# Kernel optimization log

Measured on AMD Instinct MI355X. Metric: run time of the kernel, lower is better.

The kernel has to match this reference:

```python
import math
import jax, jax.numpy as jnp
from jax import lax
import numpy as np

D_MODEL = 1024
BATCH = 32
SEQ = 256
DEPTH = 4
DEC_BATCH = 8
DEC_SEQ = 4096
PAST_LEN = 512

GRID_W = 64
W_HY = 512
HY_ORDER = 2
HY_BANDS = 8
HY_POS_FEAT = 1 + 2 * HY_BANDS
HY_FILT_HID = 64
HY_DECAY_TARGET = 1e-2
HY_FAST_PCT = 0.3
HY_SLOW_PCT = 1.5
ATT_HEADS = 8
ATT_KV_HEADS = 2
ATT_GROUP = ATT_HEADS // ATT_KV_HEADS
HEAD_DIM = 64
W_ATT = ATT_HEADS * HEAD_DIM
W_KV = ATT_KV_HEADS * HEAD_DIM
ATT_WINDOW = 128
BLOCK = 128
RET_HEADS = 8
RET_DIM = 64
W_RET = RET_HEADS * RET_DIM
RET_CHUNK = 128
ROPE_BASE = 10000.0
EPS = 1e-6
NEG = -1e30
N_BRANCH = 3
IN_SPLITS = (3 * W_HY, W_HY, W_ATT, W_KV, W_KV, W_ATT, W_RET, W_RET, W_RET, W_RET)
IN_DIM = sum(IN_SPLITS)


def rmsnorm(x, w):
    xf = x.astype(jnp.float32)
    return xf * lax.rsqrt(jnp.mean(xf * xf, axis=-1, keepdims=True) + EPS) * w.astype(jnp.float32)


def adaln(cond, w_mod, b_mod):
    mod = (jax.nn.silu(cond) @ w_mod + b_mod).astype(jnp.float32)
    shift, scale, gate = jnp.split(mod[:, None, :], 3, axis=-1)
    return shift, scale, gate


def axial_rope_tables(L):
    rows = L // GRID_W
    row = jnp.repeat(jnp.arange(rows), GRID_W).astype(jnp.float32)
    col = jnp.tile(jnp.arange(GRID_W), rows).astype(jnp.float32)
    quarter = HEAD_DIM // 4
    inv = ROPE_BASE ** (-jnp.arange(quarter, dtype=jnp.float32) / quarter)
    ang = jnp.concatenate([row[:, None] * inv, col[:, None] * inv], axis=-1)
    return jnp.cos(ang), jnp.sin(ang)


def apply_axial_rope(x, rope):
    cos, sin = rope
    q = HEAD_DIM // 4

    def rot(hx, c, s):
        h1, h2 = hx[..., :q], hx[..., q:]
        return jnp.concatenate([h1 * c - h2 * s, h1 * s + h2 * c], axis=-1)

    xf = x.astype(jnp.float32)
    xr = rot(xf[..., :2 * q], cos[:, None, :q], sin[:, None, :q])
    xc = rot(xf[..., 2 * q:], cos[:, None, q:], sin[:, None, q:])
    return jnp.concatenate([xr, xc], axis=-1)


def short_conv(u, w):
    L = u.shape[1]
    up = jnp.pad(u, ((0, 0), (1, 1), (0, 0)))
    return up[:, :L] * w[0] + up[:, 1:L + 1] * w[1] + up[:, 2:] * w[2]


def hyena_filters(L, w1, b1, freq, w2):
    t = jnp.linspace(0.0, 1.0, L, dtype=jnp.float32)[:, None]
    w = 2.0 * math.pi * jnp.arange(L, dtype=jnp.float32)[:, None] / L
    f = jnp.linspace(1e-4, HY_BANDS - 1, HY_BANDS, dtype=jnp.float32)[None, :]
    z = jnp.concatenate([t, jnp.cos(f * w), -jnp.sin(f * w)], axis=-1)
    hid = jnp.sin(freq.astype(jnp.float32) * (z @ w1.astype(jnp.float32) + b1.astype(jnp.float32)))
    h = (hid @ w2.astype(jnp.float32)).reshape(L, HY_ORDER, 2, W_HY)
    max_decay = math.log(HY_DECAY_TARGET) / HY_FAST_PCT
    min_decay = math.log(HY_DECAY_TARGET) / HY_SLOW_PCT
    deltas = jnp.linspace(min_decay, max_decay, W_HY, dtype=jnp.float32)
    window = jnp.exp(-t * jnp.abs(deltas))
    h = h * window[:, None, None, :]
    return h / jnp.sum(jnp.abs(h), axis=(0, 2), keepdims=True)


def fft_conv(u, h):
    L = u.shape[1]
    uf = jnp.fft.rfft(u, n=2 * L, axis=1)
    hf = jnp.fft.rfft(h, n=2 * L, axis=0)
    return jnp.fft.irfft(uf * hf[None], n=2 * L, axis=1)[:, :L]


def bidir_long_conv(u, h_fwd, h_bwd, skip):
    fwd = fft_conv(u, h_fwd)
    bwd = jnp.flip(fft_conv(jnp.flip(u, axis=1), h_bwd), axis=1)
    return fwd + bwd + u * skip.astype(jnp.float32)


def hyena_branch(u, conv_w, w1, b1, freq, w2, skip):
    L = u.shape[1]
    u = short_conv(u, conv_w).astype(jnp.float32)
    v, x1, x2 = jnp.split(u, 3, axis=-1)
    h = hyena_filters(L, w1, b1, freq, w2)
    z = x1 * bidir_long_conv(v, h[:, 0, 0], h[:, 0, 1], skip[0])
    z = x2 * bidir_long_conv(z, h[:, 1, 0], h[:, 1, 1], skip[1])
    return z


def sink_attend(q, k, v, bias, sink):
    s = jnp.einsum('bqhgd,bkhd->bhgqk', q.astype(jnp.float32), k.astype(jnp.float32)) * (HEAD_DIM ** -0.5)
    if bias is not None:
        s = s + bias
    sk = sink.astype(jnp.float32)[None, :, :, None, None]
    m = jnp.maximum(jnp.max(s, axis=-1, keepdims=True), sk)
    p = jnp.exp(s - m)
    denom = jnp.sum(p, axis=-1, keepdims=True) + jnp.exp(sk - m)
    return jnp.einsum('bhgqk,bkhd->bqhgd', p / denom, v.astype(jnp.float32))


def context_attention(q, k, v, sink):
    B, Lc = q.shape[:2]
    nb = Lc // BLOCK
    qb = q.reshape(B, nb, BLOCK, ATT_KV_HEADS, ATT_GROUP, HEAD_DIM).transpose(1, 0, 2, 3, 4, 5)
    out = lax.map(lambda qi: sink_attend(qi, k, v, None, sink), qb)
    return out.transpose(1, 0, 2, 3, 4, 5).reshape(B, Lc, W_ATT)


def latent_attention(q, k, v, k_ctx, v_ctx, sink):
    B, L = q.shape[:2]
    nb = L // BLOCK
    span = BLOCK + 2 * ATT_WINDOW
    q = q.astype(jnp.float32)
    kp = jnp.pad(k.astype(jnp.float32), ((0, 0), (ATT_WINDOW, ATT_WINDOW), (0, 0), (0, 0)))
    vp = jnp.pad(v.astype(jnp.float32), ((0, 0), (ATT_WINDOW, ATT_WINDOW), (0, 0), (0, 0)))
    kc = k_ctx.astype(jnp.float32)
    vc = v_ctx.astype(jnp.float32)
    rel = (jnp.arange(span)[None, :] - ATT_WINDOW) - jnp.arange(BLOCK)[:, None]
    band_ok = jnp.abs(rel) <= ATT_WINDOW
    ctx_bias = jnp.zeros((BLOCK, kc.shape[1]), jnp.float32)

    def blk(i):
        start = i * BLOCK
        qi = lax.dynamic_slice_in_dim(q, start, BLOCK, axis=1)
        ki = lax.dynamic_slice_in_dim(kp, start, span, axis=1)
        vi = lax.dynamic_slice_in_dim(vp, start, span, axis=1)
        key_abs = start - ATT_WINDOW + jnp.arange(span)
        ok = band_ok & ((key_abs >= 0) & (key_abs < L))[None, :]
        bias = jnp.concatenate([jnp.where(ok, 0.0, NEG).astype(jnp.float32), ctx_bias], axis=1)
        kk = jnp.concatenate([ki, kc], axis=1)
        vv = jnp.concatenate([vi, vc], axis=1)
        return sink_attend(qi, kk, vv, bias, sink)

    out = lax.map(blk, jnp.arange(nb))
    return out.transpose(1, 0, 2, 3, 4, 5).reshape(B, L, W_ATT)


def retention_scan(q, k, v, log_g, s0):
    B, L, H, D = q.shape
    C = RET_CHUNK
    nc = L // C

    def chunks(a):
        return a.reshape(B, nc, C, H, D).transpose(1, 0, 3, 2, 4)

    i = jnp.arange(C, dtype=jnp.float32)
    lg = log_g[:, None]
    diff = i[:, None] - i[None, :]
    dmat = jnp.where(diff >= 0, jnp.exp(lg[..., None] * jnp.maximum(diff, 0.0)), 0.0)
    q_dec = jnp.exp(lg * (i + 1.0))[..., None]
    k_dec = jnp.exp(lg * (C - 1.0 - i))[..., None]
    c_dec = jnp.exp(lg * float(C))[..., None]

    def step(s, xs):
        qc, kc, vc = xs
        inner = jnp.einsum('bhij,bhjd->bhid', jnp.einsum('bhid,bhjd->bhij', qc, kc) * dmat, vc)
        cross = jnp.einsum('bhid,bhde->bhie', qc * q_dec, s)
        s_new = c_dec * s + jnp.einsum('bhjd,bhje->bhde', kc * k_dec, vc)
        return s_new, inner + cross

    s_fin, o = lax.scan(step, s0.astype(jnp.float32), (chunks(q), chunks(k), chunks(v)))
    return o.transpose(1, 0, 3, 2, 4).reshape(B, L, H, D), s_fin


def retention_branch(q, k, v, theta, gn, s0, rope):
    B, L = q.shape[:2]
    q = q.reshape(B, L, RET_HEADS, RET_DIM).astype(jnp.float32)
    k = k.reshape(B, L, RET_HEADS, RET_DIM).astype(jnp.float32)
    v = v.reshape(B, L, RET_HEADS, RET_DIM).astype(jnp.float32)
    if rope is not None:
        q = apply_axial_rope(q, rope)
        k = apply_axial_rope(k, rope)
    k = k * (RET_DIM ** -0.5)
    lg = jax.nn.log_sigmoid(theta.astype(jnp.float32))
    o_f, s_f = retention_scan(q, k, v, lg[0], s0[:, 0])
    o_b, s_b = retention_scan(jnp.flip(q, 1), jnp.flip(k, 1), jnp.flip(v, 1), lg[1], s0[:, 1])
    o = o_f + jnp.flip(o_b, 1)
    o = o * lax.rsqrt(jnp.mean(o * o, axis=-1, keepdims=True) + EPS)
    o = o.reshape(B, L, W_RET) * gn.astype(jnp.float32)
    return o, jnp.stack([s_f, s_b], axis=1)


def mixer_layer(x, cond, p, rope, ctx):
    B, L, _ = x.shape
    shift, scale, gate = adaln(cond, p['w_mod'], p['b_mod'])
    h = (rmsnorm(x, p['norm_w']) * (1.0 + scale) + shift).astype(x.dtype)
    u = h @ p['w_in']
    idx = np.cumsum(IN_SPLITS)[:-1].tolist()
    hy_in, hy_g, qa, ka, va, ga, qr, kr, vr, gr = jnp.split(u, idx, axis=-1)

    ya = hyena_branch(hy_in, p['hy_conv'], p['hy_filt_w1'], p['hy_filt_b1'], p['hy_filt_freq'],
                      p['hy_filt_w2'], p['hy_skip']) * jax.nn.silu(hy_g.astype(jnp.float32))

    qa = qa.reshape(B, L, ATT_HEADS, HEAD_DIM)
    ka = ka.reshape(B, L, ATT_KV_HEADS, HEAD_DIM)
    va = va.reshape(B, L, ATT_KV_HEADS, HEAD_DIM)
    sink = p['attn_sink'].reshape(ATT_KV_HEADS, ATT_GROUP)
    if ctx is None:
        qg = qa.reshape(B, L, ATT_KV_HEADS, ATT_GROUP, HEAD_DIM)
        yb = context_attention(qg, ka, va, sink)
        s0 = jnp.zeros((B, 2, RET_HEADS, RET_DIM, RET_DIM), jnp.float32)
    else:
        k_ctx, v_ctx, s0 = ctx
        qg = apply_axial_rope(qa, rope).reshape(B, L, ATT_KV_HEADS, ATT_GROUP, HEAD_DIM)
        kg = apply_axial_rope(ka, rope)
        yb = latent_attention(qg, kg, va, k_ctx, v_ctx, sink)
    yb = yb * jax.nn.silu(ga.astype(jnp.float32))

    yc, s_fin = retention_branch(qr, kr, vr, p['ret_theta'], p['ret_gn'], s0, rope)
    yc = yc * jax.nn.silu(gr.astype(jnp.float32))

    g = jax.nn.sigmoid((h @ p['w_merge'] + p['b_merge']).astype(jnp.float32))
    g_a, g_b, g_c = jnp.split(g, N_BRANCH, axis=-1)
    merged = g_a * (ya @ p['w_branch_a']) + g_b * (yb @ p['w_branch_b']) + g_c * (yc @ p['w_branch_c'])
    out = merged @ p['w_out']
    x_new = (x.astype(jnp.float32) + gate * out).astype(x.dtype)
    return x_new, ka, va, s_fin


def setup_inputs(seed: int = 0) -> dict:
    key = jax.random.key(seed)
    ks = jax.random.split(key, 32)
    n = lambda i, shape: jax.random.normal(ks[i], shape, jnp.float32)
    D = D_MODEL
    gam = 1.0 - 2.0 ** (-5.0 - np.arange(RET_HEADS))
    theta0 = jnp.asarray(np.log(gam / (1.0 - gam)), jnp.float32)
    return {
# ... rest of the reference not shown
```

## Files before the change

### kernel.hip

```cpp
#include <hip/hip_runtime.h>
#include <hip/hip_cooperative_groups.h>
#include <cstdio>
namespace cg = cooperative_groups;

#define DI __device__ __forceinline__
typedef unsigned short bf16;
typedef __attribute__((ext_vector_type(8))) short bf16x8;
typedef __attribute__((ext_vector_type(4))) short bf16x4;
typedef __attribute__((ext_vector_type(16))) float f32x16;
typedef __attribute__((ext_vector_type(4))) unsigned u32x4;
typedef __attribute__((ext_vector_type(4))) float f32x4v;
#define MFMA(a, b, c) __builtin_amdgcn_mfma_f32_32x32x16_bf16((a), (b), (c), 0, 0, 0)

constexpr int DM = 1024;
constexpr int DEPTH = 4;
constexpr int T_CTX = 8192;
constexpr int T_ALL = 40960;
constexpr int TG = 24576;
constexpr int IN_DIM = 5376;
constexpr float LOG2E = 1.4426950408889634f;

constexpr size_t OFF_MODS = 0;
constexpr size_t OFF_FSUM = 458752;
constexpr size_t OFF_CTR = 491520;
// ... 436 lines not shown
      else if (nt == 20) { off = OFF_AK; pitch = 128; coloff = 0; rope = lat; cache = lat ? 0 : 1; }
      else if (nt == 21) { off = OFF_AV; pitch = 128; coloff = 0; cache = lat ? 0 : 2; }
      else if (nt < 26) { off = OFF_AG; pitch = 512; coloff = (nt - 22) * 128; }
      else if (nt < 30) { off = OFF_RQ; pitch = 512; coloff = (nt - 26) * 128; rope = lat; }
      else if (nt < 34) { off = OFF_RK; pitch = 512; coloff = (nt - 30) * 128; rope = lat; }
      else if (nt < 38) { off = OFF_RV; pitch = 512; coloff = (nt - 34) * 128; }
      else { off = OFF_RG; pitch = 512; coloff = (nt - 38) * 128; }
      bf16* dst = (bf16*)(p.ws + off);
      const float2* rt = (const float2*)(p.ws + OFF_ROPE);
#pragma unroll 2
      for (int it = 0; it < 8; ++it) {
        const int cid = tid + 512 * it, row = cid >> 4, cc = cid & 15;
        const float* sp = S + row * 132 + cc * 8;
        float v[8];
#pragma unroll
        for (int j = 0; j < 8; ++j) v[j] = sp[j];
        if (cache) {
          float* co = p.out + (cache == 1 ? OUT_CK : OUT_CV) + ((size_t)((tg0 >> 8) * 4 + layer) * 256 + row) * 128 + cc * 8;
          *(float4*)co = make_float4(v[0], v[1], v[2], v[3]);
          *(float4*)(co + 4) = make_float4(v[4], v[5], v[6], v[7]);
        }
        if (rope) {
          const int hd0 = (cc * 8) & 63, q = hd0 >> 4;
          const int tpos = (tg0 - T_CTX + row) & 4095;
          const float2* tb = rt + tpos * 32 + (q >> 1) * 16 + (hd0 & 15);
          const float* pp = sp + ((q & 1) ? -16 : 16);
          const float sg = (q & 1) ? 1.f : -1.f;
#pragma unroll
          for (int j = 0; j < 8; ++j) {
            const float2 cs = tb[j];
            v[j] = v[j] * cs.x + sg * pp[j] * cs.y;
          }
        }
        bf16x8 o;
#pragma unroll
        for (int j = 0; j < 8; ++j) o[j] = (short)f2bf(v[j]);
        *(bf16x8*)(dst + (size_t)(m0 + row) * pitch + coloff + cc * 8) = o;
      }
    }
  }
}

template <int NBT, int L>
DI void hyena_item(const Params& p, int layer, int var, int tlbase, int c, char* smem) {
  constexpr int NP = 32 / NBT, NT = (L / 8) / (32 * NP), UP = L + 8;
  bf16* U = (bf16*)smem;
  bf16* X1 = U + NBT * UP;
  bf16* X2 = X1 + NBT * UP;
  bf16* GR = X2 + NBT * UP;
  bf16* GR1 = GR + 2 * L + 8;
  const int tid = otid(), lane = tid & 63, wave = tid >> 6;
  const int n = lane & 31, hh = lane >> 5, b = n & (NBT - 1), pp = n / NBT;
  const bf16* hyT = (const bf16*)(p.ws + OFF_HYT);
  const float* fs = (const float*)(p.ws + OFF_FSUM) + (layer * 2 + var) * 1024;
  const float* gsrc = (const float*)(p.ws + (var == 0 ? OFF_GL : OFF_GC));
  __syncthreads();
#pragma unroll 1
  for (int part = 0; part < 3; ++part) {
    const bf16* src = hyT + ((size_t)(part * 512 + c)) * TG + tlbase;
    bf16* dstb = part == 0 ? U : part == 1 ? X1 : X2;
    const float w0 = p.hy_conv[(layer * 3 + 0) * 1536 + part * 512 + c];
    const float w1 = p.hy_conv[(layer * 3 + 1) * 1536 + part * 512 + c];
    const float w2 = p.hy_conv[(layer * 3 + 2) * 1536 + part * 512 + c];
#pragma unroll
    for (int it = 0; it < NBT * L / 8 / 512; ++it) {
      const int id = tid + 512 * it;
      const int bb = id / (L / 8), t8 = (id % (L / 8)) * 8;
      const bf16* s = src + bb * L + t8;
      const bf16x8 xv = *(const bf16x8*)s;
      float x[10];
      x[0] = t8 > 0 ? bf2f(s[-1]) : 0.f;
      x[9] = t8 + 8 < L ? bf2f(s[8]) : 0.f;
#pragma unroll
      for (int j = 0; j < 8; ++j) x[j + 1] = bf2f((bf16)xv[j]);
      bf16x8 o;
#pragma unroll
      for (int j = 0; j < 8; ++j) o[j] = (short)f2bf(w0 * x[j] + w1 * x[j + 1] + w2 * x[j + 2]);
      *(bf16x8*)(dstb + bb * UP + t8) = o;
    }
  }
  const int wbase = wave * (L / 8);
  const int dmin = -(wbase + (NT - 1) * 32 * NP + 32 * (NP - 1)), dmax = L - 16 - wbase;
  f32x16 acc[NT];
#pragma unroll 1
  for (int o = 0; o < 2; ++o) {
    {
      const float inv = 1.f / fs[o * 512 + c];
      const float* gs = gsrc + ((size_t)(o * 512 + c)) * (2 * L);
      const float skip = p.hy_skip[(layer * 2 + o) * 512 + c];
#pragma unroll 8
      for (int y = tid; y < 2 * L; y += 512) {
        float v = gs[y] * inv;
        if (y == L) v = (gs[L] + gs[0]) * inv + skip;
        if (y == 0) v = 0.f;
        const bf16 bv = f2bf(v);
        GR[y] = bv;
        if (y > 0) GR1[y - 1] = bv;
      }
      if (tid == 0) GR1[2 * L - 1] = 0;
    }
    __syncthreads();
#pragma unroll
    for (int q = 0; q < NT; ++q) acc[q] = zero16();
#pragma unroll 1
    for (int d = dmin; d <= dmax; d += 16) {
      const unsigned* gp = (const unsigned*)(((n & 1) ? GR1 - 1 : GR) + (L - n + d + 8 * hh));
      typedef __attribute__((ext_vector_type(4))) unsigned u4;
      u4 aw;
#pragma unroll
      for (int j = 0; j < 4; ++j) aw[j] = gp[j];
      const bf16x8 a = __builtin_bit_cast(bf16x8, aw);
#pragma unroll
      for (int q = 0; q < NT; ++q) {
        const int s0 = wbase + q * 32 * NP + 32 * pp + d;
        bf16x8 bb;
#pragma unroll
        for (int j = 0; j < 8; ++j) bb[j] = 0;
        if (s0 >= 0 && s0 <= L - 16) bb = *(const bf16x8*)(U + b * UP + s0 + 8 * hh);
        acc[q] = MFMA(a, bb, acc[q]);
      }
    }
    __syncthreads();
    if (o == 0) {
#pragma unroll
      for (int q = 0; q < NT; ++q)
#pragma unroll
        for (int i = 0; i < 16; ++i) {
          const int t = wbase + q * 32 * NP + 32 * pp + crow(i, hh);
          U[b * UP + t] = f2bf(bf2f(X1[b * UP + t]) * acc[q][i]);
        }
    } else {
      const bf16* gate = hyT + ((size_t)(3 * 512 + c)) * TG + tlbase;
#pragma unroll
      for (int q = 0; q < NT; ++q)
#pragma unroll
        for (int g4 = 0; g4 < 4; ++g4) {
          const int t = wbase + q * 32 * NP + 32 * pp + 8 * g4 + 4 * hh;
          const bf16x4 gv = *(const bf16x4*)(gate + b * L + t);
          bf16x4 ov;
#pragma unroll
          for (int j = 0; j < 4; ++j)
            ov[j] = (short)f2bf(bf2f(X2[b * UP + t + j]) * acc[q][4 * g4 + j] * siluf(bf2f((bf16)gv[j])));
          *(bf16x4*)(U + b * UP + t) = ov;
        }
      __syncthreads();
      bf16* yat = (bf16*)(p.ws + OFF_YA) + (size_t)c * TG + tlbase;
      for (int id = tid; id < NBT * L / 8; id += 512) {
        const int bb = id / (L / 8), t8 = (id % (L / 8)) * 8;
        *(bf16x8*)(yat + bb * L + t8) = *(const bf16x8*)(U + bb * UP + t8);
      }
    }
  }
}

DI void attn_item(const Params& p, int layer, bool lat, int tlbase, int bglob, int kvh, int qblk, char* smem) {
  bf16* Ks = (bf16*)smem;
  bf16* VT = Ks + 64 * 72;
  const int tid = otid(), lane = tid & 63, wave = tid >> 6;
  const int r = lane & 31, hh = lane >> 5;
  const int head = kvh * 4 + (wave >> 1);
  const int qi = qblk * 64 + (wave & 1) * 32 + r;
  const int tlq = tlbase + qi;
  const bf16* aq = (const bf16*)(p.ws + OFF_AQ);
  const bf16* ak = (const bf16*)(p.ws + OFF_AK);
  const bf16* av = (const bf16*)(p.ws + OFF_AV);
  bf16* ag = (bf16*)(p.ws + OFF_AG);
  bf16x8 bq[4];
#pragma unroll
  for (int ks = 0; ks < 4; ++ks) bq[ks] = *(const bf16x8*)(aq + (size_t)tlq * 512 + head * 64 + ks * 16 + hh * 8);
  const float sink2 = p.attn_sink[layer * 8 + head] * LOG2E;
  const float SC = 0.125f * LOG2E;
  float m = sink2, lsum = 0.f;
  f32x16 O[2];
  O[0] = zero16();
  O[1] = zero16();
  const int t_lo = lat ? (2 - qblk > 0 ? 2 - qblk : 0) : 0;
  const int t_hi = lat ? (65 - qblk < 4 ? 65 - qblk : 4) : 3;
  const int nw = t_hi - t_lo + 1;
  const int ntot = lat ? nw + 8 : nw;
  const int lj = tid >> 3, lkc = (tid & 7) * 8;
  u32x4 pr0, pr1, pr2, pr3;
  pr2 = u32x4{0, 0, 0, 0};
  pr3 = u32x4{0, 0, 0, 0};
  {
    const int kp = lat ? qblk * 64 - 128 + t_lo * 64 : 0;
    const size_t o = (size_t)(tlbase + kp + lj) * 128 + kvh * 64 + lkc;
    pr0 = *(const u32x4*)(ak + o);
    pr1 = *(const u32x4*)(av + o);
  }
#pragma unroll 1
  for (int n = 0; n < ntot; ++n) {
    const bool from_cache = lat && n >= nw;
    const bool window = lat && n < nw;
    const int kpos0 = from_cache ? (n - nw) * 64 : (lat ? qblk * 64 - 128 + (t_lo + n) * 64 : n * 64);
    lds_barrier();
    {
      bf16x8 kv, vv;
      if (from_cache) {
        const f32x4v k0 = __builtin_bit_cast(f32x4v, pr0), k1 = __builtin_bit_cast(f32x4v, pr1);
        const f32x4v v0 = __builtin_bit_cast(f32x4v, pr2), v1 = __builtin_bit_cast(f32x4v, pr3);
#pragma unroll
        for (int e = 0; e < 4; ++e) {
          kv[e] = (short)f2bf(k0[e]);
          kv[4 + e] = (short)f2bf(k1[e]);
          vv[e] = (short)f2bf(v0[e]);
          vv[4 + e] = (short)f2bf(v1[e]);
        }
      } else {
        kv = __builtin_bit_cast(bf16x8, pr0);
        vv = __builtin_bit_cast(bf16x8, pr1);
      }
      *(bf16x8*)(Ks + lj * 72 + lkc) = kv;
#pragma unroll
      for (int jj = 0; jj < 8; ++jj) VT[(lkc + jj) * 68 + lj] = (bf16)vv[jj];
    }
    lds_barrier();
    {
      const int nn = n + 1 < ntot ? n + 1 : n;
      if (lat && nn >= nw) {
        const size_t o = ((((size_t)bglob * 4 + layer) * 512 + (nn - nw) * 64 + lj) * 2 + kvh) * 64 + lkc;
        pr0 = *(const u32x4*)(p.cache_k + o);
        pr1 = *(const u32x4*)(p.cache_k + o + 4);
        pr2 = *(const u32x4*)(p.cache_v + o);
        pr3 = *(const u32x4*)(p.cache_v + o + 4);
      } else {
        const int kp = lat ? qblk * 64 - 128 + (t_lo + nn) * 64 : nn * 64;
        const size_t o = (size_t)(tlbase + kp + lj) * 128 + kvh * 64 + lkc;
        pr0 = *(const u32x4*)(ak + o);
        pr1 = *(const u32x4*)(av + o);
      }
    }
    f32x16 sc[2];
#pragma unroll
    for (int sub = 0; sub < 2; ++sub) {
      sc[sub] = zero16();
#pragma unroll
      for (int ks = 0; ks < 4; ++ks) {
        const bf16x8 a = *(const bf16x8*)(Ks + (sub * 32 + r) * 72 + ks * 16 + hh * 8);
        sc[sub] = MFMA(a, bq[ks], sc[sub]);
      }
    }
    float mx = -3.0e38f;
#pragma unroll
    for (int sub = 0; sub < 2; ++sub)
#pragma unroll
      for (int i = 0; i < 16; ++i) {
        float sv = sc[sub][i] * SC;
        if (window) {
          const int diff = qi - (kpos0 + sub * 32 + crow(i, hh));
          if (diff > 128 || diff < -128) sv = -1e30f;
        }
        sc[sub][i] = sv;
        mx = fmaxf(mx, sv);
      }
    mx = fmaxf(mx, __shfl_xor(mx, 32));
    const float mnew = fmaxf(m, mx);
    const float alpha = __builtin_amdgcn_exp2f(m - mnew);
    m = mnew;
    float ps = 0.f;
#pragma unroll
    for (int sub = 0; sub < 2; ++sub)
#pragma unroll
      for (int i = 0; i < 16; ++i) {
        sc[sub][i] = __builtin_amdgcn_exp2f(sc[sub][i] - m);
        ps += sc[sub][i];
      }
    lsum = lsum * alpha + ps;
    if (__builtin_amdgcn_ballot_w64(alpha != 1.f) != 0) {
#pragma unroll
      for (int i = 0; i < 16; ++i) {
        O[0][i] *= alpha;
        O[1][i] *= alpha;
      }
    }
#pragma unroll
    for (int sub = 0; sub < 2; ++sub)
#pragma unroll
      for (int st = 0; st < 2; ++st) {
        const bf16x8 pf = pack8(sc[sub], st);
#pragma unroll
        for (int mi = 0; mi < 2; ++mi) {
          const bf16* vp = VT + (mi * 32 + r) * 68 + sub * 32 + 16 * st + 4 * hh;
          const bf16x4 lo = *(const bf16x4*)vp, hi = *(const bf16x4*)(vp + 8);
          const bf16x8 va = __builtin_shufflevector(lo, hi, 0, 1, 2, 3, 4, 5, 6, 7);
          O[mi] = MFMA(va, pf, O[mi]);
        }
      }
  }
  const float ltot = lsum + __shfl_xor(lsum, 32) + exp2f(sink2 - m);
  const float inv = 1.f / ltot;
#pragma unroll
  for (int mi = 0; mi < 2; ++mi)
#pragma unroll
    for (int g4 = 0; g4 < 4; ++g4) {
      bf16* gp = ag + (size_t)tlq * 512 + head * 64 + mi * 32 + 8 * g4 + 4 * hh;
      const bf16x4 gv = *(const bf16x4*)gp;
      bf16x4 o;
#pragma unroll
      for (int j = 0; j < 4; ++j) o[j] = (short)f2bf(O[mi][4 * g4 + j] * inv * siluf(bf2f((bf16)gv[j])));
      *(bf16x4*)gp = o;
    }
}

DI void ret_item(const Params& p, int layer, bool lat, int NC, int tlbase, int bglob, int hd, char* smem) {
  const int tid = otid(), lane = tid & 63, wave = tid >> 6;
  const int dir = wave >> 2, w4 = wave & 3, r = lane & 31, hh = lane >> 5, dt = tid & 255;
  bf16* Ks = (bf16*)smem + dir * 31232;
  bf16* KdT = Ks + 128 * 72;
  bf16* VT = KdT + 64 * 136;
  bf16* ST = VT + 64 * 136;
  const bf16* rq = (const bf16*)(p.ws + OFF_RQ);
  const bf16* rk = (const bf16*)(p.ws + OFF_RK);
  const bf16* rv = (const bf16*)(p.ws + OFF_RV);
  bf16* rg = (bf16*)(p.ws + OFF_RG);
  bf16* ofb = (bf16*)(p.ws + OFF_OFB);
  const float theta = p.ret_theta[(layer * 2 + dir) * 8 + hd];
  const float lg2 = -log1pf(expf(-theta)) * LOG2E;
  const float cdec = exp2f(lg2 * 128.f);
  const int etile = w4 >> 1, dtile = w4 & 1;
  f32x16 Sacc;
  if (lat) {
    const float* s0 = p.state_ret + ((((size_t)bglob * 4 + layer) * 2 + dir) * 8 + hd) * 4096;
#pragma unroll
    for (int i = 0; i < 16; ++i) Sacc[i] = s0[(dtile * 32 + r) * 64 + etile * 32 + crow(i, hh)];
  } else {
    Sacc = zero16();
  }
  __syncthreads();
#pragma unroll
  for (int i = 0; i < 16; ++i) ST[(etile * 32 + crow(i, hh)) * 72 + dtile * 32 + r] = f2bf(Sacc[i]);
#pragma unroll 1
  for (int step = 0; step < NC; ++step) {
    const int ch = dir ? NC - 1 - step : step;
    const int tl0 = tlbase + ch * 128;
    const int iq = w4 * 32 + r, tlq = tl0 + iq;
    const bool second = step >= NC / 2;
    bf16x8 kv[4], vv[4], bq[4];
    bf16x4 pp[8], pg[8];
    const int jrow = dt & 127;
#pragma unroll
    for (int i = 0; i < 4; ++i) {
      const int kc = ((dt >> 7) + 2 * i) * 8;
      const size_t o = (size_t)(tl0 + jrow) * 512 + hd * 64 + kc;
      kv[i] = *(const bf16x8*)(rk + o);
      vv[i] = *(const bf16x8*)(rv + o);
    }
#pragma unroll
    for (int ks = 0; ks < 4; ++ks) bq[ks] = *(const bf16x8*)(rq + (size_t)tlq * 512 + hd * 64 + ks * 16 + hh * 8);
    if (second) {
#pragma unroll
      for (int mi = 0; mi < 2; ++mi)
#pragma unroll
        for (int g4 = 0; g4 < 4; ++g4) {
          const size_t o = (size_t)tlq * 512 + hd * 64 + mi * 32 + 8 * g4 + 4 * hh;
          pp[mi * 4 + g4] = *(const bf16x4*)(ofb + o);
          pg[mi * 4 + g4] = *(const bf16x4*)(rg + o);
        }
    } else {
#pragma unroll
      for (int i = 0; i < 8; ++i) {
        pp[i] = bf16x4{0, 0, 0, 0};
        pg[i] = bf16x4{0, 0, 0, 0};
      }
    }
    {
      const float kd = exp2f(lg2 * (float)(dir ? jrow : 127 - jrow)) * 0.125f;
#pragma unroll
      for (int i = 0; i < 4; ++i) {
        const int kc = ((dt >> 7) + 2 * i) * 8;
        *(bf16x8*)(Ks + jrow * 72 + kc) = kv[i];
#pragma unroll
        for (int jj = 0; jj < 8; ++jj) {
          KdT[(kc + jj) * 136 + jrow] = f2bf(bf2f((bf16)kv[i][jj]) * kd);
          VT[(kc + jj) * 136 + jrow] = (bf16)vv[i][jj];
        }
      }
    }
    __syncthreads();
    f32x16 O[2];
    {
      const float qd = exp2f(lg2 * (float)(dir ? 128 - iq : iq + 1));
#pragma unroll
      for (int mi = 0; mi < 2; ++mi) {
        f32x16 oc = zero16();
#pragma unroll
        for (int ks = 0; ks < 4; ++ks) {
          const bf16x8 a = *(const bf16x8*)(ST + (mi * 32 + r) * 72 + ks * 16 + hh * 8);
          oc = MFMA(a, bq[ks], oc);
        }
#pragma unroll
        for (int i = 0; i < 16; ++i) O[mi][i] = oc[i] * qd;
      }
    }
#pragma unroll 1
    for (int jt = 0; jt < 4; ++jt) {
      if (dir == 0 ? (jt <= w4) : (jt >= w4)) {
        f32x16 s = zero16();
#pragma unroll
        for (int ks = 0; ks < 4; ++ks) {
          const bf16x8 a = *(const bf16x8*)(Ks + (jt * 32 + r) * 72 + ks * 16 + hh * 8);
          s = MFMA(a, bq[ks], s);
        }
#pragma unroll
        for (int i = 0; i < 16; ++i) {
          const int j = jt * 32 + crow(i, hh);
          const int diff = dir ? j - iq : iq - j;
          s[i] = diff >= 0 ? s[i] * 0.125f * __builtin_amdgcn_exp2f(lg2 * (float)diff) : 0.f;
        }
#pragma unroll
        for (int st = 0; st < 2; ++st) {
          const bf16x8 pf = pack8(s, st);
#pragma unroll
          for (int mi = 0; mi < 2; ++mi) {
            const bf16* vp = VT + (mi * 32 + r) * 136 + jt * 32 + 16 * st + 4 * hh;
            const bf16x4 lo = *(const bf16x4*)vp, hi = *(const bf16x4*)(vp + 8);
            const bf16x8 va = __builtin_shufflevector(lo, hi, 0, 1, 2, 3, 4, 5, 6, 7);
            O[mi] = MFMA(va, pf, O[mi]);
          }
        }
      }
    }
#pragma unroll
    for (int i = 0; i < 16; ++i) Sacc[i] *= cdec;
#pragma unroll 2
    for (int jk = 0; jk < 8; ++jk) {
      const bf16x8 a = *(const bf16x8*)(VT + (etile * 32 + r) * 136 + jk * 16 + hh * 8);
      const bf16x8 bb = *(const bf16x8*)(KdT + (dtile * 32 + r) * 136 + jk * 16 + hh * 8);
      Sacc = MFMA(a, bb, Sacc);
    }
    if (!second) {
#pragma unroll
      for (int mi = 0; mi < 2; ++mi)
#pragma unroll
        for (int g4 = 0; g4 < 4; ++g4) {
          bf16x4 o;
#pragma unroll
          for (int j = 0; j < 4; ++j) o[j] = (short)f2bf(O[mi][4 * g4 + j]);
          *(bf16x4*)(ofb + (size_t)tlq * 512 + hd * 64 + mi * 32 + 8 * g4 + 4 * hh) = o;
        }
    } else {
      float ss = 0.f;
#pragma unroll
      for (int mi = 0; mi < 2; ++mi)
#pragma unroll
        for (int g4 = 0; g4 < 4; ++g4) {
          const bf16x4 pv = pp[mi * 4 + g4];
#pragma unroll
          for (int j = 0; j < 4; ++j) {
            const float v = O[mi][4 * g4 + j] + bf2f((bf16)pv[j]);
            O[mi][4 * g4 + j] = v;
            ss += v * v;
          }
        }
      ss += __shfl_xor(ss, 32);
      const float rn = rsqrtf(ss * (1.f / 64.f) + 1e-6f);
#pragma unroll
      for (int mi = 0; mi < 2; ++mi)
#pragma unroll
        for (int g4 = 0; g4 < 4; ++g4) {
          const int e0 = hd * 64 + mi * 32 + 8 * g4 + 4 * hh;
          bf16* gp = rg + (size_t)tlq * 512 + e0;
          const bf16x4 gv = pg[mi * 4 + g4];
          const float4 gn = *(const float4*)(p.ret_gn + layer * 512 + e0);
          bf16x4 o;
          o[0] = (short)f2bf(O[mi][4 * g4 + 0] * rn * gn.x * siluf(bf2f((bf16)gv[0])));
          o[1] = (short)f2bf(O[mi][4 * g4 + 1] * rn * gn.y * siluf(bf2f((bf16)gv[1])));
          o[2] = (short)f2bf(O[mi][4 * g4 + 2] * rn * gn.z * siluf(bf2f((bf16)gv[2])));
          o[3] = (short)f2bf(O[mi][4 * g4 + 3] * rn * gn.w * siluf(bf2f((bf16)gv[3])));
          *(bf16x4*)gp = o;
        }
    }
    __builtin_amdgcn_fence(__ATOMIC_SEQ_CST, "workgroup");
    __syncthreads();
#pragma unroll
    for (int i = 0; i < 16; ++i) ST[(etile * 32 + crow(i, hh)) * 72 + dtile * 32 + r] = f2bf(Sacc[i]);
  }
  if (!lat) {
    float* so = p.out + OUT_ST + ((((size_t)bglob * 4 + layer) * 2 + dir) * 8 + hd) * 4096;
#pragma unroll
    for (int i = 0; i < 16; ++i) so[(dtile * 32 + r) * 64 + etile * 32 + crow(i, hh)] = Sacc[i];
  }
}

DI void p2(const Params& p, int layer, int grp, char* smem, int* s_item) {
  int* ctr = (int*)(p.ws + OFF_CTR) + layer * 2 + grp;
  const int n_rl = 32, n_hl = 512, n_al = 512;
  const int n_hc = grp ? 0 : 512, n_rc = grp ? 0 : 256, n_ac = grp ? 0 : 256;
  const int total = n_rl + n_hl + n_al + n_hc + n_rc + n_ac;
  const int latbase = grp ? 0 : T_CTX;
  const int latb0 = grp ? 4 : 0;
  for (;;) {
    __syncthreads();
    if (threadIdx.x == 0) *s_item = atomicAdd(ctr, 1);
    __syncthreads();
    int it = *s_item;
    if (it >= total) break;
    if (it < n_rl) {
      const int b = it >> 3, hd = it & 7;
      ret_item(p, layer, true, 32, latbase + b * 4096, latb0 + b, hd, smem);
      continue;
    }
    it -= n_rl;
    if (it < n_hl) { hyena_item<4, 4096>(p, layer, 0, latbase, it, smem); continue; }
    it -= n_hl;
    if (it < n_al) {
      const int b = it >> 7, kvh = (it >> 6) & 1, qb = it & 63;
      attn_item(p, layer, true, latbase + b * 4096, latb0 + b, kvh, qb, smem);
      continue;
    }
    it -= n_al;
    if (it < n_hc) { hyena_item<32, 256>(p, layer, 1, 0, it, smem); continue; }
    it -= n_hc;
    if (it < n_rc) {
      const int b = it >> 3, hd = it & 7;
      ret_item(p, layer, false, 2, b * 256, b, hd, smem);
      continue;
    }
    it -= n_rc;
    {
      const int b = it >> 3, kvh = (it >> 2) & 1, qb = it & 3;
      attn_item(p, layer, false, b * 256, b, kvh, qb, smem);
    }
  }
}

DI unsigned pk2(float a, float b) { return (unsigned)f2bf(a) | ((unsigned)f2bf(b) << 16); }
DI float pklo(unsigned u) { return __uint_as_float(u << 16); }
DI float pkhi(unsigned u) { return __uint_as_float(u & 0xffff0000u); }
DI void p3a(const Params& p, int layer, int grp, char* smem) {
  const int tgn = grp ? 16384 : TG;
  const int mtiles = tgn / 256, ntot = mtiles * 8;
  const int tid = otid(), lane = tid & 63, wave = tid >> 6;
  const int wm = wave >> 1, wn = wave & 1, r = lane & 31, h = lane >> 5;
  const bf16* H = (const bf16*)(p.ws + OFF_H);
  const bf16* wl = (const bf16*)(p.ws + OFF_W) + (size_t)layer * W_LAYER;
  bf16* MG = (bf16*)(p.ws + OFF_MERGED);
  u32x4 ra[2][4], rb[2][2];
  bool pre = false;
  const bf16* YaT = (const bf16*)(p.ws + OFF_YA);
  for (int id = blockIdx.x; id < ntot; id += gridDim.x) {
    const int m0 = ((id >> 7) * 16 + (id & 15)) * 256, n0 = ((id & 127) >> 4) * 128;
    const int idn = id + gridDim.x;
    const bool hn = idn < ntot;
    const int m0n = ((idn >> 7) * 16 + (idn & 15)) * 256, n0n = ((idn & 127) >> 4) * 128;
    unsigned mgp[2][2][8];
#pragma unroll
    for (int a = 0; a < 2; ++a)
#pragma unroll
      for (int b = 0; b < 2; ++b)
#pragma unroll
        for (int i = 0; i < 8; ++i) mgp[a][b][i] = 0u;
#pragma unroll 1
    for (int br = 0; br < 3; ++br) {
      const GemmSrc gate = mksrc(H + (size_t)m0 * 1024, 1024, wl + W_MG + (size_t)(br * 1024 + n0) * 1024, 1024, 0);
      const bf16* WB = wl + (br == 0 ? W_A : br == 1 ? W_B : W_C);
      const GemmSrc bsrc = br == 0 ? mksrc(YaT + m0, TG, WB + (size_t)n0 * 512, 512, 1)
                                   : mksrc((const bf16*)(p.ws + (br == 1 ? OFF_AG : OFF_RG)) + (size_t)m0 * 512, 512, WB + (size_t)n0 * 512, 512, 0);
      const GemmSrc after = br < 2 ? mksrc(H + (size_t)m0 * 1024, 1024, wl + W_MG + (size_t)((br + 1) * 1024 + n0) * 1024, 1024, 0)
                                   : mksrc(H + (size_t)m0n * 1024, 1024, wl + W_MG + (size_t)n0n * 1024, 1024, 0);
      unsigned sg[2][2][8];
      {
        f32x16 ag[2][2];
#pragma unroll
        for (int a = 0; a < 2; ++a)
#pragma unroll
          for (int b = 0; b < 2; ++b) ag[a][b] = zero16();
        gemm_main<2, false>(gate, 1024, ag, smem, ra, rb, false, bsrc, false);
#pragma unroll
        for (int ni = 0; ni < 2; ++ni) {
          const float bias = p.b_merge[layer * 3072 + br * 1024 + n0 + wn * 64 + ni * 32 + r];
#pragma unroll
          for (int mi = 0; mi < 2; ++mi) {
#pragma unroll
            for (int i = 0; i < 8; ++i)
              sg[mi][ni][i] = pk2(sigmf(ag[mi][ni][2 * i] + bias), sigmf(ag[mi][ni][2 * i + 1] + bias));
            __builtin_amdgcn_sched_barrier(0);
          }
        }
      }
      f32x16 ay[2][2];
#pragma unroll
      for (int a = 0; a < 2; ++a)
#pragma unroll
        for (int b = 0; b < 2; ++b) ay[a][b] = zero16();
      if (br == 0) gemm_main<2, true>(bsrc, 512, ay, smem, ra, rb, false, after, false);
      else gemm_main<2, false>(bsrc, 512, ay, smem, ra, rb, false, after, false);
#pragma unroll
      for (int mi = 0; mi < 2; ++mi)
#pragma unroll
        for (int ni = 0; ni < 2; ++ni) {
#pragma unroll
          for (int i = 0; i < 8; ++i) {
            const float lo = pklo(mgp[mi][ni][i]) + pklo(sg[mi][ni][i]) * ay[mi][ni][2 * i];
            const float hi = pkhi(mgp[mi][ni][i]) + pkhi(sg[mi][ni][i]) * ay[mi][ni][2 * i + 1];
            mgp[mi][ni][i] = pk2(lo, hi);
          }
          __builtin_amdgcn_sched_barrier(0);
        }
    }
#pragma unroll
    for (int mi = 0; mi < 2; ++mi)
#pragma unroll
      for (int ni = 0; ni < 2; ++ni)
#pragma unroll
        for (int i = 0; i < 8; ++i) {
          bf16* d = MG + (size_t)(m0 + wm * 64 + mi * 32) * 1024 + n0 + wn * 64 + ni * 32 + r;
          d[(size_t)crow(2 * i, h) * 1024] = (bf16)(mgp[mi][ni][i] & 0xffffu);
          d[(size_t)crow(2 * i + 1, h) * 1024] = (bf16)(mgp[mi][ni][i] >> 16);
        }
  }
}

DI void p3b(const Params& p, int layer, int grp, char* smem) {
  const int g0 = grp ? TG : 0, tgn = grp ? 16384 : TG;
  const int mtiles = tgn / 256, ntot = mtiles * 8;
  const int tid = otid(), lane = tid & 63, wave = tid >> 6;
  const int wm = wave >> 1, wn = wave & 1, r = lane & 31, h = lane >> 5;
  const bf16* MG = (const bf16*)(p.ws + OFF_MERGED);
  const bf16* WoT = (const bf16*)(p.ws + OFF_W) + (size_t)layer * W_LAYER + W_O;
  const float* mods = (const float*)(p.ws + OFF_MODS);
  u32x4 ra[2][4], rb[2][2];
  bool pre = false;
  for (int id = blockIdx.x; id < ntot; id += gridDim.x) {
    const int band = id >> 7, rem = id & 127;
    const int mt = band * 16 + (rem & 15), nt = rem >> 4;
    const int m0 = mt * 256, n0 = nt * 128;
    const int idn = id + gridDim.x;
    const bool hn = idn < ntot;
    const int m0n = ((idn >> 7) * 16 + (idn & 15)) * 256, n0n = ((idn & 127) >> 4) * 128;
    f32x16 acc[2][2];
#pragma unroll
    for (int a = 0; a < 2; ++a)
#pragma unroll
      for (int b = 0; b < 2; ++b) acc[a][b] = zero16();
    gemm_main<2, false>(mksrc(MG + (size_t)m0 * 1024, 1024, WoT + (size_t)n0 * 1024, 1024, 0), 1024, acc, smem, ra, rb, pre,
                        mksrc(MG + (size_t)m0n * 1024, 1024, WoT + (size_t)n0n * 1024, 1024, 0), hn);
    pre = true;
    const int tg0 = g0 + m0;
    const float* gate = mods + (layer * 9 + cond_of(tg0)) * 3072 + 2048;
    const float *qxp = launder(p.x_prompt), *qxs = launder(p.x_sample), *qo = launder(p.out);
    const float* xsb = layer == 0 ? (tg0 < T_CTX ? qxp + (size_t)tg0 * DM : qxs + (size_t)(tg0 - T_CTX) * DM) : qo + (size_t)tg0 * DM;
    float* xdb = p.out + (size_t)tg0 * DM;
#pragma unroll
    for (int ni = 0; ni < 2; ++ni) {
      const int col = n0 + wn * 64 + ni * 32 + r;
      const float gt = gate[col];
#pragma unroll
      for (int mi = 0; mi < 2; ++mi)
#pragma unroll
        for (int i = 0; i < 16; ++i) {
          const int ro = (wm * 64 + mi * 32 + crow(i, h)) * DM + col;
          xdb[ro] = xsb[ro] + gt * acc[mi][ni][i];
        }
    }
  }
}

DI void final_norm(const Params& p) {
  const int tid_ = otid();
  const int lane = tid_ & 63, wave = tid_ >> 6;
  for (int it = blockIdx.x; it < T_ALL / 8; it += gridDim.x) {
    const int tg = it * 8 + wave;
    float* x = p.out + (size_t)tg * DM;
    float4 v[4];
    float ss = 0.f;
#pragma unroll
    for (int i = 0; i < 4; ++i) {
      v[i] = *(const float4*)(x + (lane + 64 * i) * 4);
      ss += v[i].x * v[i].x + v[i].y * v[i].y + v[i].z * v[i].z + v[i].w * v[i].w;
    }
#pragma unroll
    for (int o = 32; o > 0; o >>= 1) ss += __shfl_xor(ss, o);
    const float rstd = rsqrtf(ss * (1.f / 1024.f) + 1e-6f);
#pragma unroll
    for (int i = 0; i < 4; ++i) {
      const int col = (lane + 64 * i) * 4;
      const float4 w = *(const float4*)(p.final_w + col);
      *(float4*)(x + col) = make_float4(v[i].x * rstd * w.x, v[i].y * rstd * w.y, v[i].z * rstd * w.z, v[i].w * rstd * w.w);
    }
  }
}


#define XB_TMO 128
#define XB_XCNT(j) (256 + 64 * (j))
#define XB_XSUB(j) (1280 + 64 * (j))
#define XB_XGEN(j) (2304 + 64 * (j))
#define XB_TOP 3328
#define XB_TOPGEN 3392
#define XB_SPIN_CAP (1u << 22)
DI unsigned xb_ld(unsigned* p) { return __hip_atomic_load(p, __ATOMIC_RELAXED, __HIP_MEMORY_SCOPE_AGENT); }
DI unsigned xb_add(unsigned* p, unsigned v) { return __hip_atomic_fetch_add(p, v, __ATOMIC_RELAXED, __HIP_MEMORY_SCOPE_AGENT); }
DI unsigned xb_xcc_id() { return (unsigned)__builtin_amdgcn_s_getreg((3 << 11) | 20) & 0xFu; }
#define XB_SPIN(cond, bar)                                          \
  do {                                                              \
    unsigned _sp = 0;                                               \
    while (cond) {                                                  \
      __builtin_amdgcn_s_sleep(1);                                  \
      if ((++_sp & 255u) == 0u) {                                   \
        if (xb_ld(&(bar)[XB_TMO])) break;                           \
        if (_sp > XB_SPIN_CAP) {                                    \
          atomicAdd(&(bar)[XB_TMO], 1u);                            \
          break;                                                    \
        }                                                           \
      }                                                             \
    }                                                               \
  } while (0)
struct XcdBarrier {
  unsigned* bar;
  unsigned x;
  volatile unsigned* st;
};
DI void xcd_barrier_complete(unsigned* bar, unsigned x, unsigned& nloc, unsigned& nx) {
  const unsigned G = gridDim.x;
  unsigned sum, cnt, mine, sp = 0u;
  for (;;) {
    sum = 0u; cnt = 0u; mine = 0u;
#pragma unroll
    for (unsigned j = 0; j < 16; ++j) {
      const unsigned c = xb_ld(&bar[XB_XCNT(j)]);
      sum += c;
      cnt += (c > 0u) ? 1u : 0u;
      mine = (j == x) ? c : mine;
    }
    if (sum == G) break;
    __builtin_amdgcn_s_sleep(1);
    if ((++sp & 255u) == 0u) {
      if (xb_ld(&bar[XB_TMO])) break;
      if (sp > XB_SPIN_CAP) { atomicAdd(&bar[XB_TMO], 1u); break; }
    }
  }
  nloc = mine > 0u ? mine : 1u;
  nx = cnt > 0u ? cnt : 1u;
}
DI void xcd_barrier(char* ws, volatile unsigned* st) {
  asm volatile("" : "+s"(ws));
  XcdBarrier b;
  b.bar = (unsigned*)(ws + OFF_BAR);
  b.x = xb_xcc_id();
  b.st = st;
  asm volatile("s_waitcnt vmcnt(0)" ::: "memory");
  __syncthreads();
  if (threadIdx.x == 0) {
    unsigned* bar = b.bar;
    __builtin_amdgcn_s_waitcnt(0);
    unsigned nloc = b.st[0], nx = b.st[1];
    if (nloc == 0u) {
      xcd_barrier_complete(bar, b.x, nloc, nx);
      b.st[0] = nloc;
      b.st[1] = nx;
    }
    const unsigned old = xb_add(&bar[XB_XSUB(b.x)], 1u);
    const unsigned gen = old / nloc;
    if (old + 1u == (gen + 1u) * nloc) {
      __builtin_amdgcn_fence(__ATOMIC_RELEASE, "agent");
      asm volatile("s_waitcnt vmcnt(0)" ::: "memory");
      const unsigned og = xb_add(&bar[XB_TOP], 1u);
      const unsigned tg = og / nx;
      if (og + 1u == (tg + 1u) * nx) xb_add(&bar[XB_TOPGEN], 1u);
      else XB_SPIN(xb_ld(&bar[XB_TOPGEN]) == tg, bar);
      __builtin_amdgcn_fence(__ATOMIC_ACQUIRE, "agent");
      xb_add(&bar[XB_XGEN(b.x)], 1u);
      asm volatile("s_waitcnt vmcnt(0)" ::: "memory");
    } else {
      XB_SPIN(xb_ld(&bar[XB_XGEN(b.x)]) == gen, bar);
      __builtin_amdgcn_fence(__ATOMIC_ACQUIRE, "agent");
      asm volatile("s_waitcnt vmcnt(0)" ::: "memory");
    }
  }
  __syncthreads();
}

__global__ void __launch_bounds__(512) mega(Params p) {
  __shared__ __attribute__((aligned(16))) char smem[SMEM_BYTES];
  __shared__ __attribute__((aligned(16))) unsigned xb_words[4];
  __shared__ int s_item;
  cg::grid_group grid = cg::this_grid();
  if (threadIdx.x == 0) { xb_words[0] = 0u; xb_words[1] = 0u; xb_words[2] = 0u; xb_words[3] = 0u; }
  __syncthreads();
  if (threadIdx.x == 0) (void)xb_add(&((unsigned*)(p.ws + OFF_BAR))[XB_XCNT(xb_xcc_id())], 1u);
  phase0(p, smem);
  grid.sync();
#pragma unroll 1
  for (int layer = 0; layer < DEPTH; ++layer) {
#pragma unroll 1
    for (int grp = 0; grp < 2; ++grp) {
      int ly = layer, gp = grp;
      asm volatile("" : "+s"(ly), "+s"(gp));
      p1a(p, ly, gp, smem);
      xcd_barrier(p.ws, xb_words);
      asm volatile("" : "+s"(ly), "+s"(gp));
      p1b(p, ly, gp, smem);
      xcd_barrier(p.ws, xb_words);
      asm volatile("" : "+s"(ly), "+s"(gp));
      p2(p, ly, gp, smem, &s_item);
      xcd_barrier(p.ws, xb_words);
      asm volatile("" : "+s"(ly), "+s"(gp));
      p3a(p, ly, gp, smem);
      xcd_barrier(p.ws, xb_words);
      asm volatile("" : "+s"(ly), "+s"(gp));
      p3b(p, ly, gp, smem);
      xcd_barrier(p.ws, xb_words);
    }
  }
  final_norm(p);
}

extern "C" void kernel_launch(void* const* d_in, const int* in_sizes, int n_in, void* d_out, int out_size, void* d_ws,
                              size_t ws_size, hipStream_t stream) {
  static int grid_blocks = 0;
  if (!grid_blocks) {
    int dev = 0, cus = 0, per_cu = 0;
    hipGetDevice(&dev);
    hipDeviceGetAttribute(&cus, hipDeviceAttributeMultiprocessorCount, dev);
    hipOccupancyMaxActiveBlocksPerMultiprocessor(&per_cu, mega, 512, 0);
    if (per_cu < 1) per_cu = 1;
    if (per_cu > 1) per_cu = 1;
    grid_blocks = cus * per_cu;
  }
  Params p{};
  const float** pp = (const float**)&p;
  for (int i = 0; i < 27; ++i) pp[i] = (const float*)d_in[i];
  p.out = (float*)d_out;
  p.ws = (char*)d_ws;
  if (ws_size < WS_NEEDED) fprintf(stderr, "workspace too small: %zu < %zu\n", ws_size, (size_t)WS_NEEDED);
  hipMemsetAsync(d_ws, 0, ZERO_BYTES, stream);
  void* args[] = {&p};
  hipError_t e = hipLaunchCooperativeKernel((void*)mega, dim3(grid_blocks), dim3(512), args, 0, stream);
  if (e != hipSuccess) fprintf(stderr, "cooperative launch failed: %s (grid %d)\n", hipGetErrorString(e), grid_blocks);
}
```

Measured before the change: 10.18 ms.

## Replace retention block barriers with per-direction LDS spin barriers and prefetch next chunk

In the bidirectional retention scan, the two directions (4 waves each) now synchronise with their own LDS-counter spin barriers instead of full-workgroup __syncthreads, so forward and backward scans no longer wait on each other. Cross-direction ordering for the second half is handled by per-wave progress flags polled before reading the other direction's partial output. The next chunk's K/V/Q loads are issued before the barrier to overlap global latency with compute. Separately, the merge GEMM drops its cross-tile 'after' prefetch. This adds spin-wait cost, timeout-bounded loops and memory-ordering risk.

```diff
diff --git a/kernel.hip b/kernel.hip
--- a/kernel.hip
+++ b/kernel.hip
@@ -762,6 +762,15 @@
     }
 }
 
+DI void dir_barrier(volatile unsigned* cnt, unsigned& target, int lane) {
+  asm volatile("s_waitcnt lgkmcnt(0)" ::: "memory");
+  target += 4u;
+  if (lane == 0) __hip_atomic_fetch_add((unsigned*)cnt, 1u, __ATOMIC_RELAXED, __HIP_MEMORY_SCOPE_WORKGROUP);
+  unsigned spins = 0;
+  while (*cnt < target && ++spins < (1u << 22)) __builtin_amdgcn_s_sleep(1);
+  asm volatile("" ::: "memory");
+}
+
 DI void ret_item(const Params& p, int layer, bool lat, int NC, int tlbase, int bglob, int hd, char* smem) {
   const int tid = otid(), lane = tid & 63, wave = tid >> 6;
   const int dir = wave >> 2, w4 = wave & 3, r = lane & 31, hh = lane >> 5, dt = tid & 255;
@@ -786,43 +795,37 @@
   } else {
     Sacc = zero16();
   }
+  volatile unsigned* sy = (volatile unsigned*)(smem + 124928);
+  if (tid < 16) sy[tid] = 0u;
+  unsigned btarget = 0u;
   __syncthreads();
 #pragma unroll
   for (int i = 0; i < 16; ++i) ST[(etile * 32 + crow(i, hh)) * 72 + dtile * 32 + r] = f2bf(Sacc[i]);
+  bf16x8 kv[4], vv[4], nq[4];
+  {
+    const int ftl0 = tlbase + (dir ? NC - 1 : 0) * 128;
+#pragma unroll
+    for (int i = 0; i < 4; ++i) {
+      const int kc = ((dt >> 7) + 2 * i) * 8;
+      const size_t o = (size_t)(ftl0 + (dt & 127)) * 512 + hd * 64 + kc;
+      kv[i] = *(const bf16x8*)(rk + o);
+      vv[i] = *(const bf16x8*)(rv + o);
+    }
+#pragma unroll
+    for (int ks = 0; ks < 4; ++ks) nq[ks] = *(const bf16x8*)(rq + (size_t)(ftl0 + w4 * 32 + r) * 512 + hd * 64 + ks * 16 + hh * 8);
+  }
 #pragma unroll 1
   for (int step = 0; step < NC; ++step) {
+    const int tid_s = otid();
+    const int lane = tid_s & 63, r = lane & 31, hh = lane >> 5, dt = tid_s & 255;
     const int ch = dir ? NC - 1 - step : step;
     const int tl0 = tlbase + ch * 128;
     const int iq = w4 * 32 + r, tlq = tl0 + iq;
     const bool second = step >= NC / 2;
-    bf16x8 kv[4], vv[4], bq[4];
-    bf16x4 pp[8], pg[8];
+    bf16x8 bq[4];
     const int jrow = dt & 127;
 #pragma unroll
-    for (int i = 0; i < 4; ++i) {
-      const int kc = ((dt >> 7) + 2 * i) * 8;
-      const size_t o = (size_t)(tl0 + jrow) * 512 + hd * 64 + kc;
-      kv[i] = *(const bf16x8*)(rk + o);
-      vv[i] = *(const bf16x8*)(rv + o);
-    }
-#pragma unroll
-    for (int ks = 0; ks < 4; ++ks) bq[ks] = *(const bf16x8*)(rq + (size_t)tlq * 512 + hd * 64 + ks * 16 + hh * 8);
-    if (second) {
-#pragma unroll
-      for (int mi = 0; mi < 2; ++mi)
-#pragma unroll
-        for (int g4 = 0; g4 < 4; ++g4) {
-          const size_t o = (size_t)tlq * 512 + hd * 64 + mi * 32 + 8 * g4 + 4 * hh;
-          pp[mi * 4 + g4] = *(const bf16x4*)(ofb + o);
-          pg[mi * 4 + g4] = *(const bf16x4*)(rg + o);
-        }
-    } else {
-#pragma unroll
-      for (int i = 0; i < 8; ++i) {
-        pp[i] = bf16x4{0, 0, 0, 0};
-        pg[i] = bf16x4{0, 0, 0, 0};
-      }
-    }
+    for (int ks = 0; ks < 4; ++ks) bq[ks] = nq[ks];
     {
       const float kd = exp2f(lg2 * (float)(dir ? jrow : 127 - jrow)) * 0.125f;
 #pragma unroll
@@ -836,7 +839,20 @@
         }
       }
     }
-    __syncthreads();
+    {
+      const int nstep = step + 1 < NC ? step + 1 : step;
+      const int ntl0 = tlbase + (dir ? NC - 1 - nstep : nstep) * 128;
+#pragma unroll
+      for (int i = 0; i < 4; ++i) {
+        const int kc = ((dt >> 7) + 2 * i) * 8;
+        const size_t o = (size_t)(ntl0 + jrow) * 512 + hd * 64 + kc;
+        kv[i] = *(const bf16x8*)(rk + o);
+        vv[i] = *(const bf16x8*)(rv + o);
+      }
+#pragma unroll
+      for (int ks = 0; ks < 4; ++ks) nq[ks] = *(const bf16x8*)(rq + (size_t)(ntl0 + w4 * 32 + r) * 512 + hd * 64 + ks * 16 + hh * 8);
+    }
+    dir_barrier(sy + dir, btarget, lane);
     f32x16 O[2];
     {
       const float qd = exp2f(lg2 * (float)(dir ? 128 - iq : iq + 1));
@@ -899,12 +915,18 @@
           *(bf16x4*)(ofb + (size_t)tlq * 512 + hd * 64 + mi * 32 + 8 * g4 + 4 * hh) = o;
         }
     } else {
+      {
+        volatile unsigned* pr = sy + 2 + (1 - dir) * 4 + w4;
+        unsigned spins = 0;
+        while (*pr < (unsigned)(NC - step) && ++spins < (1u << 22)) __builtin_amdgcn_s_sleep(1);
+        asm volatile("" ::: "memory");
+      }
       float ss = 0.f;
 #pragma unroll
       for (int mi = 0; mi < 2; ++mi)
 #pragma unroll
         for (int g4 = 0; g4 < 4; ++g4) {
-          const bf16x4 pv = pp[mi * 4 + g4];
+          const bf16x4 pv = *(const bf16x4*)(ofb + (size_t)tlq * 512 + hd * 64 + mi * 32 + 8 * g4 + 4 * hh);
 #pragma unroll
           for (int j = 0; j < 4; ++j) {
             const float v = O[mi][4 * g4 + j] + bf2f((bf16)pv[j]);
@@ -920,7 +942,7 @@
         for (int g4 = 0; g4 < 4; ++g4) {
           const int e0 = hd * 64 + mi * 32 + 8 * g4 + 4 * hh;
           bf16* gp = rg + (size_t)tlq * 512 + e0;
-          const bf16x4 gv = pg[mi * 4 + g4];
+          const bf16x4 gv = *(const bf16x4*)gp;
           const float4 gn = *(const float4*)(p.ret_gn + layer * 512 + e0);
           bf16x4 o;
           o[0] = (short)f2bf(O[mi][4 * g4 + 0] * rn * gn.x * siluf(bf2f((bf16)gv[0])));
@@ -930,8 +952,11 @@
           *(bf16x4*)gp = o;
         }
     }
-    __builtin_amdgcn_fence(__ATOMIC_SEQ_CST, "workgroup");
-    __syncthreads();
+    if (!second) {
+      asm volatile("s_waitcnt vmcnt(0)" ::: "memory");
+      if (lane == 0) sy[2 + dir * 4 + w4] = (unsigned)(step + 1);
+    }
+    dir_barrier(sy + dir, btarget, lane);
 #pragma unroll
     for (int i = 0; i < 16; ++i) ST[(etile * 32 + crow(i, hh)) * 72 + dtile * 32 + r] = f2bf(Sacc[i]);
   }
@@ -996,13 +1021,9 @@
   const bf16* wl = (const bf16*)(p.ws + OFF_W) + (size_t)layer * W_LAYER;
   bf16* MG = (bf16*)(p.ws + OFF_MERGED);
   u32x4 ra[2][4], rb[2][2];
-  bool pre = false;
   const bf16* YaT = (const bf16*)(p.ws + OFF_YA);
   for (int id = blockIdx.x; id < ntot; id += gridDim.x) {
     const int m0 = ((id >> 7) * 16 + (id & 15)) * 256, n0 = ((id & 127) >> 4) * 128;
-    const int idn = id + gridDim.x;
-    const bool hn = idn < ntot;
-    const int m0n = ((idn >> 7) * 16 + (idn & 15)) * 256, n0n = ((idn & 127) >> 4) * 128;
     unsigned mgp[2][2][8];
 #pragma unroll
     for (int a = 0; a < 2; ++a)
@@ -1016,8 +1037,6 @@
       const bf16* WB = wl + (br == 0 ? W_A : br == 1 ? W_B : W_C);
       const GemmSrc bsrc = br == 0 ? mksrc(YaT + m0, TG, WB + (size_t)n0 * 512, 512, 1)
                                    : mksrc((const bf16*)(p.ws + (br == 1 ? OFF_AG : OFF_RG)) + (size_t)m0 * 512, 512, WB + (size_t)n0 * 512, 512, 0);
-      const GemmSrc after = br < 2 ? mksrc(H + (size_t)m0 * 1024, 1024, wl + W_MG + (size_t)((br + 1) * 1024 + n0) * 1024, 1024, 0)
-                                   : mksrc(H + (size_t)m0n * 1024, 1024, wl + W_MG + (size_t)n0n * 1024, 1024, 0);
       unsigned sg[2][2][8];
       {
         f32x16 ag[2][2];
@@ -1043,8 +1062,8 @@
       for (int a = 0; a < 2; ++a)
 #pragma unroll
         for (int b = 0; b < 2; ++b) ay[a][b] = zero16();
-      if (br == 0) gemm_main<2, true>(bsrc, 512, ay, smem, ra, rb, false, after, false);
-      else gemm_main<2, false>(bsrc, 512, ay, smem, ra, rb, false, after, false);
+      if (br == 0) gemm_main<2, true>(bsrc, 512, ay, smem, ra, rb, false, bsrc, false);
+      else gemm_main<2, false>(bsrc, 512, ay, smem, ra, rb, false, bsrc, false);
 #pragma unroll
       for (int mi = 0; mi < 2; ++mi)
 #pragma unroll
@@ -1058,16 +1077,20 @@
           __builtin_amdgcn_sched_barrier(0);
         }
     }
-#pragma unroll
-    for (int mi = 0; mi < 2; ++mi)
-#pragma unroll
-      for (int ni = 0; ni < 2; ++ni)
-#pragma unroll
-        for (int i = 0; i < 8; ++i) {
-          bf16* d = MG + (size_t)(m0 + wm * 64 + mi * 32) * 1024 + n0 + wn * 64 + ni * 32 + r;
-          d[(size_t)crow(2 * i, h) * 1024] = (bf16)(mgp[mi][ni][i] & 0xffffu);
-          d[(size_t)crow(2 * i + 1, h) * 1024] = (bf16)(mgp[mi][ni][i] >> 16);
-        }
+    {
+      const int t2 = otid(), l2 = t2 & 63, w2 = t2 >> 6;
+      const int wm2 = w2 >> 1, wn2 = w2 & 1, r2 = l2 & 31, h2 = l2 >> 5;
+#pragma unroll
+      for (int mi = 0; mi < 2; ++mi)
+#pragma unroll
+        for (int ni = 0; ni < 2; ++ni)
+#pragma unroll
+          for (int i = 0; i < 8; ++i) {
+            bf16* d = MG + (size_t)(m0 + wm2 * 64 + mi * 32) * 1024 + n0 + wn2 * 64 + ni * 32 + r2;
+            d[(size_t)crow(2 * i, h2) * 1024] = (bf16)(mgp[mi][ni][i] & 0xffffu);
+            d[(size_t)crow(2 * i + 1, h2) * 1024] = (bf16)(mgp[mi][ni][i] >> 16);
+          }
+    }
   }
 }
 
```

Measured after the change: 10.17 ms. No clear change (-0.1%).
